# Kernel tuning notes

Hardware: AMD Instinct MI355X
Metric: run time of the kernel (lower is better)

## Reference

```python
import math
import jax, jax.numpy as jnp
from jax import lax
import numpy as np

D_MODEL = 1024
BATCH = 8
SEQ = 2048
DEPTH = 4
DEC_BATCH = 1
DEC_SEQ = 16384

N_Q_HEADS = 8
N_KV_HEADS = 2
Q_PER_KV = N_Q_HEADS // N_KV_HEADS
HEAD_DIM = D_MODEL // N_Q_HEADS
DIFF_DIM = HEAD_DIM // 2
D_FF = 2816
BLOCK_Q = 128
WINDOW = 128
GRID_W = 64
N_BUCKETS = 32
MAX_DISTANCE = 128
ROPE_THETA = 10000.0
EPS = 1e-6
N_SUBLAYERS = 3
N_BRANCH = 3
N_BIAS_HEADS = 2 * N_Q_HEADS
Q_W = N_Q_HEADS * HEAD_DIM
KV_W = N_KV_HEADS * HEAD_DIM
BRANCH_IN = Q_W + 2 * KV_W
W_IN_COLS = N_BRANCH * BRANCH_IN + N_BRANCH * D_MODEL
NEG = -1e30


F32 = jnp.float32


def rms_norm(x, g):
    x32 = x.astype(F32)
    y = x32 * lax.rsqrt(jnp.mean(x32 * x32, axis=-1, keepdims=True) + EPS)
    return (y * g.astype(F32)).astype(x.dtype)


def t5_bucket(rel):
    half = N_BUCKETS // 2
    max_exact = half // 2
    ret = jnp.where(rel > 0, half, 0)
    n = jnp.abs(rel)
    large = max_exact + (jnp.log(jnp.maximum(n, 1).astype(F32) / max_exact)
                         / math.log(MAX_DISTANCE / max_exact) * (half - max_exact)).astype(jnp.int32)
    large = jnp.minimum(large, half - 1)
    return ret + jnp.where(n < max_exact, n, large)


def axial_rope_tables(seq):
    rows = seq // GRID_W
    row = jnp.repeat(jnp.arange(rows), GRID_W).astype(F32)
    col = jnp.tile(jnp.arange(GRID_W), rows).astype(F32)
    nfreq = HEAD_DIM // 4
    inv = ROPE_THETA ** (-jnp.arange(nfreq, dtype=F32) / nfreq)
    ang_r = row[:, None] * inv
    ang_c = col[:, None] * inv
    ang = jnp.concatenate([ang_r, ang_r, ang_c, ang_c], axis=-1)
    return jnp.cos(ang), jnp.sin(ang)


def rotate_half(u):
    u1, u2 = jnp.split(u, 2, axis=-1)
    return jnp.concatenate([-u2, u1], axis=-1)


def apply_axial_rope(x, cos, sin):
    x32 = x.astype(F32)
    xr, xc = jnp.split(x32, 2, axis=-1)
    rot = jnp.concatenate([rotate_half(xr), rotate_half(xc)], axis=-1)
    return (x32 * cos[None, :, None, :] + rot * sin[None, :, None, :]).astype(x.dtype)


def to_blocks(q):
    b, s = q.shape[:2]
    return q.reshape(b, s // BLOCK_Q, BLOCK_Q, N_KV_HEADS, Q_PER_KV, -1).transpose(1, 0, 2, 3, 4, 5)


def from_blocks(o):
    nb, b = o.shape[:2]
    return o.transpose(1, 0, 2, 3, 4, 5).reshape(b, nb * BLOCK_Q, -1)


def axial_rope_attention(q, k, v, cos, sin):
    q = apply_axial_rope(q, cos, sin)
    k = apply_axial_rope(k, cos, sin)
    scale = HEAD_DIM ** -0.5

    def block(qb):
        sc = jnp.einsum('bqgrd,bkgd->bgrqk', qb, k).astype(F32) * scale
        p = jax.nn.softmax(sc, axis=-1).astype(v.dtype)
        return jnp.einsum('bgrqk,bkgd->bqgrd', p, v)

    return from_blocks(lax.map(block, to_blocks(q)))


def sink_window_attention(q, k, v, sink, bias_table):
    b, s = q.shape[:2]
    nb = s // BLOCK_Q
    pad = ((0, 0), (BLOCK_Q, BLOCK_Q), (0, 0), (0, 0))

    def band(t):
        tp = jnp.pad(t, pad).reshape(b, nb + 2, BLOCK_Q, N_KV_HEADS, HEAD_DIM)
        return jnp.concatenate([tp[:, :-2], tp[:, 1:-1], tp[:, 2:]], axis=2)

    kb, vb = band(k), band(v)
    qb = q.reshape(b, nb, BLOCK_Q, N_KV_HEADS, Q_PER_KV, HEAD_DIM)
    i = jnp.arange(BLOCK_Q)
    j = jnp.arange(3 * BLOCK_Q)
    rel = j[None, :] - BLOCK_Q - i[:, None]
    kpos = jnp.arange(nb)[:, None] * BLOCK_Q - BLOCK_Q + j[None, :]
    allowed = (jnp.abs(rel) <= WINDOW)[None] & ((kpos >= 0) & (kpos < s))[:, None, :]
    bias = bias_table[:, :N_Q_HEADS][t5_bucket(rel)]
    bias = bias.transpose(2, 0, 1).reshape(N_KV_HEADS, Q_PER_KV, BLOCK_Q, 3 * BLOCK_Q).astype(F32)
    scale = HEAD_DIM ** -0.5
    sc = jnp.einsum('bnqgrd,bnkgd->bngrqk', qb, kb).astype(F32) * scale + bias
    sc = jnp.where(allowed[None, :, None, None], sc, NEG)
    sink_col = jnp.broadcast_to(sink.astype(F32).reshape(N_KV_HEADS, Q_PER_KV, 1, 1), sc.shape[:-1] + (1,))
    p = jax.nn.softmax(jnp.concatenate([sc, sink_col], axis=-1), axis=-1)[..., :-1].astype(v.dtype)
    o = jnp.einsum('bngrqk,bnkgd->bnqgrd', p, vb)
    return o.reshape(b, s, -1)


def diff_attention(q, k, v, lam, lam_init, g_subln, bias_table):
    b, s = q.shape[:2]
    nb = s // BLOCK_Q
    q1, q2 = jnp.split(q, 2, axis=-1)
    k1, k2 = jnp.split(k, 2, axis=-1)
    scale = DIFF_DIM ** -0.5
    keypos = jnp.arange(s)
    table_c = bias_table[:, N_Q_HEADS:]

    def block(args):
        idx, q1b, q2b = args
        qpos = idx * BLOCK_Q + jnp.arange(BLOCK_Q)
        rel = keypos[None, :] - qpos[:, None]
        bias = table_c[t5_bucket(rel)]
        bias = bias.transpose(2, 0, 1).reshape(N_KV_HEADS, Q_PER_KV, BLOCK_Q, s).astype(F32)
        p1 = jax.nn.softmax(jnp.einsum('bqgrd,bkgd->bgrqk', q1b, k1).astype(F32) * scale + bias, axis=-1)
        p2 = jax.nn.softmax(jnp.einsum('bqgrd,bkgd->bgrqk', q2b, k2).astype(F32) * scale + bias, axis=-1)
        w = (p1 - lam * p2).astype(v.dtype)
        return jnp.einsum('bgrqk,bkgd->bqgrd', w, v)

    o = from_blocks(lax.map(block, (jnp.arange(nb), to_blocks(q1), to_blocks(q2))))
    o = rms_norm(o.reshape(b, s, N_Q_HEADS, HEAD_DIM), g_subln) * (1.0 - lam_init)
    return o.reshape(b, s, -1)


def swiglu(h, w_in_ff, w_out_ff):
    gate, up = jnp.split(h @ w_in_ff, 2, axis=-1)
    return (jax.nn.silu(gate) * up) @ w_out_ff


def trunk(x, c, p):
    b, s, _ = x.shape
    cos, sin = axial_rope_tables(s)
    split_idx = [int(v) for v in np.cumsum([Q_W, KV_W, KV_W] * N_BRANCH)]
    for l in range(DEPTH):
        mod = (jax.nn.silu(c) @ p['w_ada'][l] + p['b_ada'][l]).reshape(b, 3 * N_SUBLAYERS, 1, D_MODEL)

        def modulate(h, jj):
            return rms_norm(h, p['g_norm'][l, jj]) * (1.0 + mod[:, 3 * jj + 1]) + mod[:, 3 * jj]

        x = x + 0.5 * mod[:, 2] * swiglu(modulate(x, 0), p['w_ff_in'][l, 0], p['w_ff_out'][l, 0])

        n = modulate(x, 1)
        qa, ka, va, qb, kb, vb, qc, kc, vc, gates = jnp.split(n @ p['w_in'][l], split_idx, axis=-1)
        hq = (b, s, N_Q_HEADS, HEAD_DIM)
        hk = (b, s, N_KV_HEADS, HEAD_DIM)
        qa = rms_norm(qa.reshape(hq), p['g_qa'][l])
        ka = rms_norm(ka.reshape(hk), p['g_ka'][l])
        out_a = axial_rope_attention(qa, ka, va.reshape(hk), cos, sin)

        qb = rms_norm(qb.reshape(hq), p['g_qb'][l])
        kb = rms_norm(kb.reshape(hk), p['g_kb'][l])
        out_b = sink_window_attention(qb, kb, vb.reshape(hk), p['sink'][l], p['rel_bias'])

        qc = rms_norm(qc.reshape(b, s, N_Q_HEADS, 2, DIFF_DIM), p['g_qc'][l]).reshape(hq)
        kc = rms_norm(kc.reshape(b, s, N_KV_HEADS, 2, DIFF_DIM), p['g_kc'][l]).reshape(hk)
        lam_init = 0.8 - 0.6 * math.exp(-0.3 * l)
        lam = (jnp.exp(jnp.sum(p['lam_q1'][l].astype(F32) * p['lam_k1'][l].astype(F32)))
               - jnp.exp(jnp.sum(p['lam_q2'][l].astype(F32) * p['lam_k2'][l].astype(F32))) + lam_init)
        out_c = diff_attention(qc, kc, vc.reshape(hk), lam, lam_init, p['g_subln'][l], p['rel_bias'])

        g_a, g_b, g_c = jnp.split(jax.nn.sigmoid(gates), N_BRANCH, axis=-1)
        merged = g_a * out_a + g_b * out_b + g_c * out_c
        x = x + mod[:, 5] * (merged @ p['w_o'][l])

        x = x + 0.5 * mod[:, 8] * swiglu(modulate(x, 2), p['w_ff_in'][l, 1], p['w_ff_out'][l, 1])
    return x


def setup_inputs(seed: int = 0) -> dict:
    key = jax.random.key(seed)
    ks = jax.random.split(key, 24)

    def nrm(k, shape, scale):
        return jax.random.normal(k, shape, F32) * scale

    return {
        'x_prompt': nrm(ks[0], (BATCH, SEQ, D_MODEL), 1.0),
        'x_sample': nrm(ks[1], (DEC_BATCH, DEC_SEQ, D_MODEL), 1.0),
        'c_prompt': nrm(ks[2], (BATCH, D_MODEL), 1.0),
        'c_sample': nrm(ks[3], (DEC_BATCH, D_MODEL), 1.0),
        'w_ada': nrm(ks[4], (DEPTH, D_MODEL, 3 * N_SUBLAYERS * D_MODEL), 0.5 * D_MODEL ** -0.5),
        'b_ada': nrm(ks[5], (DEPTH, 3 * N_SUBLAYERS * D_MODEL), 0.02),
        'g_norm': 1.0 + nrm(ks[6], (DEPTH, N_SUBLAYERS, D_MODEL), 0.02),
        'w_ff_in': nrm(ks[7], (DEPTH, 2, D_MODEL, 2 * D_FF), D_MODEL ** -0.5),
        'w_ff_out': nrm(ks[8], (DEPTH, 2, D_FF, D_MODEL), D_FF ** -0.5),
        'w_in': nrm(ks[9], (DEPTH, D_MODEL, W_IN_COLS), D_MODEL ** -0.5),
        'w_o': nrm(ks[10], (DEPTH, D_MODEL, D_MODEL), D_MODEL ** -0.5),
        'g_qa': 1.0 + nrm(ks[11], (DEPTH, HEAD_DIM), 0.02),
        'g_ka': 1.0 + nrm(ks[12], (DEPTH, HEAD_DIM), 0.02),
        'g_qb': 1.0 + nrm(ks[13], (DEPTH, HEAD_DIM), 0.02),
        'g_kb': 1.0 + nrm(ks[14], (DEPTH, HEAD_DIM), 0.02),
        'g_qc': 1.0 + nrm(ks[15], (DEPTH, DIFF_DIM), 0.02),
        'g_kc': 1.0 + nrm(ks[16], (DEPTH, DIFF_DIM), 0.02),
        'sink': nrm(ks[17], (DEPTH, N_Q_HEADS), 0.5),
        'lam_q1': nrm(ks[18], (DEPTH, DIFF_DIM), 0.1),
        'lam_k1': nrm(ks[19], (DEPTH, DIFF_DIM), 0.1),
        'lam_q2': nrm(ks[20], (DEPTH, DIFF_DIM), 0.1),
        'lam_k2': nrm(ks[21], (DEPTH, DIFF_DIM), 0.1),
        'g_subln': 1.0 + nrm(ks[22], (DEPTH, HEAD_DIM), 0.02),
        'rel_bias': nrm(ks[23], (N_BUCKETS, N_BIAS_HEADS), 0.5),
    }


def reference(x_prompt, x_sample, c_prompt, c_sample, w_ada, b_ada, g_norm, w_ff_in, w_ff_out,
              w_in, w_o, g_qa, g_ka, g_qb, g_kb, g_qc, g_kc, sink, lam_q1, lam_k1, lam_q2, lam_k2,
              g_subln, rel_bias):
    params = dict(w_ada=w_ada, b_ada=b_ada, g_norm=g_norm, w_ff_in=w_ff_in, w_ff_out=w_ff_out,
                  w_in=w_in, w_o=w_o, g_qa=g_qa, g_ka=g_ka, g_qb=g_qb, g_kb=g_kb, g_qc=g_qc,
                  g_kc=g_kc, sink=sink, lam_q1=lam_q1, lam_k1=lam_k1, lam_q2=lam_q2, lam_k2=lam_k2,
                  g_subln=g_subln, rel_bias=rel_bias)
    y_prompt = trunk(x_prompt, c_prompt, params)
    y_sample = trunk(x_sample, c_sample, params)
    return (y_prompt, y_sample)
```

## Files before the change

### kernel.hip

```cpp
#include <hip/hip_runtime.h>
#include <hip/hip_bf16.h>
#include <hip/hip_cooperative_groups.h>
#include <cstdio>
#include <cstdint>
#define N_LAUNCH_MODE 1
namespace cg = cooperative_groups;

typedef unsigned short bf16_t;
typedef short bf16x8 __attribute__((ext_vector_type(8)));
typedef short s16x4 __attribute__((ext_vector_type(4)));
typedef float f32x4 __attribute__((ext_vector_type(4)));
typedef float f32x16 __attribute__((ext_vector_type(16)));
typedef unsigned u32x4 __attribute__((ext_vector_type(4)));
typedef unsigned u32x2 __attribute__((ext_vector_type(2)));
#define LAS __attribute__((address_space(3)))

constexpr int T_TOK = 32768, DM = 1024, DFF = 2816, NFF2 = 5632, WINC = 7680, QKVW = 4608, GW = 3072;
constexpr float EPS = 1e-6f, LOG2E = 1.4426950408889634f, NEGBIG = -1e30f;
constexpr size_t WB_FFIN0 = 0, WB_FFIN1 = 11534336, WB_FFOUT0 = 23068672, WB_FFOUT1 = 28835840, WB_WIN = 34603008, WB_WO = 50331648;
constexpr size_t WS_MOD = 52428800, WS_ROPE = 53755904, WS_LUT = 53821440, WS_LAM = 53854208, WS_XN = 53854464;
constexpr size_t WS_QKV = WS_XN + 67108864, WS_GATES = WS_QKV + 301989888, WS_PARK = WS_GATES + 201326592, WS_END = WS_PARK + 67108864;
constexpr size_t WS_BAR = WS_END, WS_END2 = WS_END + 16384;
constexpr int LDS_BYTES = 131072 + 16;

// ... 173 lines not shown
#pragma unroll
                    for (int bj = 0; bj < 2; ++bj) { const f32x4 v0 = acc[ai][bj][m][0], v1 = acc[ai][bj][m][1];
                        u32x4 w; w.x = cvtpk(v0[0], v0[1]); w.y = cvtpk(v0[2], v0[3]); w.z = cvtpk(v1[0], v1[1]); w.w = cvtpk(v1[2], v1[3]);
                        *(u32x4*)(rowp + bj * HALF) = w; } }
        } else {
            const int col0 = (u.pn - 18) * BM + wc * 32 + 8 * fq;
#pragma unroll
            for (int ai = 0; ai < 2; ++ai)
#pragma unroll
                for (int m = 0; m < 4; ++m) { bf16_t* rowp = GATES + (size_t)(row0 + ai * HALF + m * 16) * GW + col0;
#pragma unroll
                    for (int bj = 0; bj < 2; ++bj) { const f32x4 v0 = acc[ai][bj][m][0], v1 = acc[ai][bj][m][1];
                        u32x4 w; w.x = cvtpk(sigm_f(v0[0]), sigm_f(v0[1])); w.y = cvtpk(sigm_f(v0[2]), sigm_f(v0[3])); w.z = cvtpk(sigm_f(v1[0]), sigm_f(v1[1])); w.w = cvtpk(sigm_f(v1[2]), sigm_f(v1[3]));
                        *(u32x4*)(rowp + bj * HALF) = w; } }
        }
    }
};
}

constexpr int LDQK = QKVW;
constexpr int SHM_V = 64 * 128 * 2, SHM_K = 64 * 128 * 2;
constexpr int ATT_WS_OFF = 2 * SHM_V + 2 * SHM_K, ATT_LUT_OFF = ATT_WS_OFF + 8 * 64 * 4;
#define KSWZ(row, colB) ((row) * 256 + ((colB) ^ (((row) & 7) << 4)))
#define SBAR() __builtin_amdgcn_sched_barrier(0)
__device__ __forceinline__ int crow(int r, int hi) { return (r & 3) + 8 * (r >> 2) + 4 * hi; }

template <int MODE>
__device__ __forceinline__ void partialSM(f32x16& p0, f32x16& p1, float& m_reg, float& mn, float& alpha, int relh, int relw_min, int relw_max, const float* lut) {
  if constexpr (MODE == 0) {
    constexpr float SCALE = 0.088388347648318440f, C = SCALE * LOG2E, THR = 8.f;
    float pmax = p0[0];
#pragma unroll
    for (int r = 1; r < 16; ++r) pmax = fmaxf(pmax, p0[r]);
#pragma unroll
    for (int r = 0; r < 16; ++r) pmax = fmaxf(pmax, p1[r]);
    { auto rr = __builtin_amdgcn_permlane32_swap(__float_as_uint(pmax), __float_as_uint(pmax), false, false);
      pmax = fmaxf(__uint_as_float(rr[0]), __uint_as_float(rr[1])); }
    if (__builtin_expect(__all(pmax - m_reg <= THR / SCALE), 1)) { mn = m_reg; alpha = 1.f; }
    else { mn = fmaxf(m_reg, pmax); alpha = __builtin_amdgcn_exp2f((m_reg - mn) * C); m_reg = mn; }
    const float mnC = -mn * C;
#pragma unroll
    for (int r = 0; r < 16; ++r) p0[r] = fmaf(p0[r], C, mnC);
#pragma unroll
    for (int r = 0; r < 16; ++r) p1[r] = fmaf(p1[r], C, mnC);
#pragma unroll
    for (int r = 0; r < 16; ++r) p0[r] = __builtin_amdgcn_exp2f(p0[r]);
  } else {
    constexpr float C = (MODE == 1 ? 0.088388347648318440f : 0.125f) * LOG2E, THR2 = 8.f * LOG2E;
    bool nearT = true; float cfar = 0.f;
    if constexpr (MODE >= 2) {
      if (relw_max <= -128) { nearT = false; cfar = lut[0]; }
      else if (relw_min >= 128) { nearT = false; cfar = lut[258]; }
      if (!nearT) {
        float pmax = p0[0];
#pragma unroll
        for (int r = 1; r < 16; ++r) pmax = fmaxf(pmax, p0[r]);
#pragma unroll
        for (int r = 0; r < 16; ++r) pmax = fmaxf(pmax, p1[r]);
        { auto rr = __builtin_amdgcn_permlane32_swap(__float_as_uint(pmax), __float_as_uint(pmax), false, false);
          pmax = fmaxf(__uint_as_float(rr[0]), __uint_as_float(rr[1])); }
        const float tmax = fmaf(pmax, C, cfar);
        if (__builtin_expect(__all(tmax - m_reg <= THR2), 1)) { mn = m_reg; alpha = 1.f; }
        else { mn = fmaxf(m_reg, tmax); alpha = __builtin_amdgcn_exp2f(m_reg - mn); m_reg = mn; }
        const float off = cfar - mn;
#pragma unroll
        for (int r = 0; r < 16; ++r) p0[r] = fmaf(p0[r], C, off);
#pragma unroll
        for (int r = 0; r < 16; ++r) p1[r] = fmaf(p1[r], C, off);
#pragma unroll
        for (int r = 0; r < 16; ++r) p0[r] = __builtin_amdgcn_exp2f(p0[r]);
        return;
      }
    }
    if (nearT) {
#pragma unroll
      for (int r = 0; r < 16; ++r) { const int i0 = relh + (r & 3) + 8 * (r >> 2);
        const int a0 = min(max(i0, -129), 129) + 129, a1 = min(max(i0 + 32, -129), 129) + 129;
        p0[r] = fmaf(p0[r], C, lut[a0]); p1[r] = fmaf(p1[r], C, lut[a1]); }
    } else {
#pragma unroll
      for (int r = 0; r < 16; ++r) { p0[r] = fmaf(p0[r], C, cfar); p1[r] = fmaf(p1[r], C, cfar); }
    }
    float pmax = p0[0];
#pragma unroll
    for (int r = 1; r < 16; ++r) pmax = fmaxf(pmax, p0[r]);
#pragma unroll
    for (int r = 0; r < 16; ++r) pmax = fmaxf(pmax, p1[r]);
    { auto rr = __builtin_amdgcn_permlane32_swap(__float_as_uint(pmax), __float_as_uint(pmax), false, false);
      pmax = fmaxf(__uint_as_float(rr[0]), __uint_as_float(rr[1])); }
    if (__builtin_expect(__all(pmax - m_reg <= THR2), 1)) { mn = m_reg; alpha = 1.f; }
    else { mn = fmaxf(m_reg, pmax); alpha = __builtin_amdgcn_exp2f(m_reg - mn); m_reg = mn; }
#pragma unroll
    for (int r = 0; r < 16; ++r) p0[r] = __builtin_amdgcn_exp2f(p0[r] - mn);
#pragma unroll
    for (int r = 0; r < 16; ++r) p1[r] = p1[r] - mn;
  }
}
__device__ __forceinline__ void finishSM(f32x16& p0, f32x16& p1, float alpha, float& l_reg, bf16x8& pa0, bf16x8& pa1, bf16x8& pa2, bf16x8& pa3) {
#pragma unroll
  for (int r = 0; r < 16; ++r) p1[r] = __builtin_amdgcn_exp2f(p1[r]);
  float ps = 0;
#pragma unroll
  for (int r = 0; r < 16; ++r) ps += p0[r];
#pragma unroll
  for (int r = 0; r < 16; ++r) ps += p1[r];
  { auto rr = __builtin_amdgcn_permlane32_swap(__float_as_uint(ps), __float_as_uint(ps), false, false);
    ps = __uint_as_float(rr[0]) + __uint_as_float(rr[1]); }
  l_reg = l_reg * alpha + ps;
#define PK4(P, BASE, OUT) do { unsigned a0 = cvtpk(P[BASE + 0], P[BASE + 1]), a1 = cvtpk(P[BASE + 2], P[BASE + 3]);   \
    unsigned b0 = cvtpk(P[BASE + 4], P[BASE + 5]), b1 = cvtpk(P[BASE + 6], P[BASE + 7]);                              \
    auto r0 = __builtin_amdgcn_permlane32_swap(a0, b0, false, false); auto r1 = __builtin_amdgcn_permlane32_swap(a1, b1, false, false); \
    u32x4 w = {r0[0], r1[0], r0[1], r1[1]}; OUT = *reinterpret_cast<bf16x8*>(&w); } while (0)
  PK4(p0, 0, pa0); PK4(p0, 8, pa1); PK4(p1, 0, pa2); PK4(p1, 8, pa3);
#undef PK4
}
template <int ND0, int DOFF>
__device__ __forceinline__ void qkt(f32x16& p0, f32x16& p1, const char* Ks, const bf16x8* qr, int r32, int hi) {
  p0 = f32x16{}; p1 = f32x16{};
#pragma unroll
  for (int d0 = 0; d0 < ND0; ++d0) { const int cb = ((d0 + DOFF) * 16 + hi * 8) * 2;
    bf16x8 b0 = *reinterpret_cast<const bf16x8*>(Ks + KSWZ(r32, cb));
    bf16x8 b1 = *reinterpret_cast<const bf16x8*>(Ks + KSWZ(32 + r32, cb));
    p0 = __builtin_amdgcn_mfma_f32_32x32x16_bf16(b0, qr[d0], p0, 0, 0, 0);
    p1 = __builtin_amdgcn_mfma_f32_32x32x16_bf16(b1, qr[d0], p1, 0, 0, 0); }
}
__device__ __forceinline__ int v_st(int k, int c) { const int kk = (k & ~0xC) | ((k & 4) << 1) | ((k & 8) >> 1); return ((kk >> 3) * 4 + (c >> 5)) * 512 + ((kk & 7) * 32 + (c & 31)) * 2; }
__device__ __forceinline__ int v_rd_base(int lane) { return ((lane & 3) << 3) | (((lane >> 2) & 3) << 6) | (((lane >> 4) & 1) << 5) | (((lane >> 5) & 1) << 8); }
constexpr int v_rd_off(int d0, int ks, int half) { return d0 * 512 + ks * 4096 + half * 2048; }
template <int OFF> __device__ __forceinline__ s16x4 tr_read(int vb) {
  s16x4 r; asm volatile("ds_read_b64_tr_b16 %0, %1 offset:%2" : "=&v"(r) : "v"(vb), "i"(OFF) : "memory"); return r;
}
template <int D0> __device__ __forceinline__ void pv_one(f32x16& od, int vb, bf16x8 pa0, bf16x8 pa1, bf16x8 pa2, bf16x8 pa3) {
  const s16x4 l0 = tr_read<v_rd_off(D0, 0, 0)>(vb), h0 = tr_read<v_rd_off(D0, 0, 1)>(vb), l1 = tr_read<v_rd_off(D0, 1, 0)>(vb), h1 = tr_read<v_rd_off(D0, 1, 1)>(vb);
  const s16x4 l2 = tr_read<v_rd_off(D0, 2, 0)>(vb), h2 = tr_read<v_rd_off(D0, 2, 1)>(vb), l3 = tr_read<v_rd_off(D0, 3, 0)>(vb), h3 = tr_read<v_rd_off(D0, 3, 1)>(vb);
  asm volatile("s_waitcnt lgkmcnt(0)" ::: "memory"); SBAR();
#define PK(L, H) (bf16x8){L[0], L[1], L[2], L[3], H[0], H[1], H[2], H[3]}
  od = __builtin_amdgcn_mfma_f32_32x32x16_bf16(pa0, PK(l0, h0), od, 0, 0, 0);
  od = __builtin_amdgcn_mfma_f32_32x32x16_bf16(pa1, PK(l1, h1), od, 0, 0, 0);
  od = __builtin_amdgcn_mfma_f32_32x32x16_bf16(pa2, PK(l2, h2), od, 0, 0, 0);
  od = __builtin_amdgcn_mfma_f32_32x32x16_bf16(pa3, PK(l3, h3), od, 0, 0, 0);
#undef PK
}
__device__ __forceinline__ void pv_d0(f32x16* o, int vb, bf16x8 pa0, bf16x8 pa1, bf16x8 pa2, bf16x8 pa3) {
  pv_one<0>(o[0], vb, pa0, pa1, pa2, pa3); pv_one<1>(o[1], vb, pa0, pa1, pa2, pa3); pv_one<2>(o[2], vb, pa0, pa1, pa2, pa3); pv_one<3>(o[3], vb, pa0, pa1, pa2, pa3);
}

struct AttnEpi {
  const bf16_t* gate;
  float* park;
  bf16_t* merged;
  const float* gsub;
  float lam, oml;
  float sinkl2;
};

template <int MODE>
__device__ __forceinline__ void attn_body(const bf16_t* __restrict__ Qb, const bf16_t* __restrict__ Kh, const bf16_t* __restrict__ Vh, int NT, int krel0,
                                          char* lds, const float* __restrict__ lutg, const AttnEpi& E) {
  constexpr int ND0 = (MODE < 2) ? 8 : 4, DOFF = (MODE == 3) ? 4 : 0;
  int tid_ = threadIdx.x; asm volatile("" : "+v"(tid_));
  const int tid = tid_, wid = tid >> 6, lane = tid & 63, r32 = lane & 31, hi = lane >> 5;
  char* V_lds = lds; char* K_lds = lds + 2 * SHM_V;
  float* wsm = (float*)(lds + ATT_WS_OFF) + wid * 64; float* li_l = wsm; float* al_l = wsm + 32;
  float* lut = (float*)(lds + ATT_LUT_OFF);
  __syncthreads();
  if constexpr (MODE != 0) { if (tid < 259) lut[tid] = lutg[tid]; }
  float m_reg = -1e30f, l_reg = 0; f32x16 o[4] = {}; bf16x8 qr[ND0];
  const bf16_t* Qw = Qb + (size_t)(wid * 32 + r32) * LDQK + hi * 8;
#pragma unroll
  for (int d0 = 0; d0 < ND0; ++d0) qr[d0] = *reinterpret_cast<const bf16x8*>(Qw + d0 * 16);
  const int sr = tid >> 4, sc = (tid & 15) * 8, vst0 = v_st(sr, sc), vst1 = v_st(32 + sr, sc);
  const int vb0 = (int)(uintptr_t)V_lds + v_rd_base(lane);
  struct { bf16x8 vs0, vs1, ks0, ks1; } sr_[2];
#define SLOAD(i, k0) do { sr_[i].vs0 = *reinterpret_cast<const bf16x8*>(&Vh[(size_t)((k0) + sr) * LDQK + sc]); sr_[i].vs1 = *reinterpret_cast<const bf16x8*>(&Vh[(size_t)((k0) + 32 + sr) * LDQK + sc]); \
    sr_[i].ks0 = *reinterpret_cast<const bf16x8*>(&Kh[(size_t)((k0) + sr) * LDQK + sc]); sr_[i].ks1 = *reinterpret_cast<const bf16x8*>(&Kh[(size_t)((k0) + 32 + sr) * LDQK + sc]); } while (0)
#define SWRITE(b, i) do { *(bf16x8*)(V_lds + (b) * SHM_V + vst0) = sr_[i].vs0;          \
    *(bf16x8*)(V_lds + (b) * SHM_V + vst1) = sr_[i].vs1; int kc = sc * 2;               \
    *(bf16x8*)(K_lds + (b) * SHM_K + KSWZ(sr, kc)) = sr_[i].ks0;                       \
    *(bf16x8*)(K_lds + (b) * SHM_K + KSWZ(32 + sr, kc)) = sr_[i].ks1; } while (0)
#define SWAIT() asm volatile("s_waitcnt vmcnt(4)" ::: "memory")
#define RESC(a) do { if (__any((a) < 1.f)) { if (hi == 0) al_l[r32] = (a); asm volatile("s_waitcnt lgkmcnt(0)" ::: "memory"); \
    _Pragma("unroll") for (int d = 0; d < 4; ++d) _Pragma("unroll") for (int r = 0; r < 16; ++r) o[d][r] *= al_l[crow(r, hi)]; } } while (0)
  const int relq = krel0 - (wid * 32 + r32) + 4 * hi, relwmin = krel0 - (wid * 32 + 31), relwmax = krel0 + 63 - wid * 32;
#define PSM(P0, P1, MN, AL, J) partialSM<MODE>(P0, P1, m_reg, MN, AL, relq + 64 * (J), relwmin + 64 * (J), relwmax + 64 * (J), lut)
  f32x16 pA0, pA1, pB0, pB1; float mnA, mnB, alA, alB; bf16x8 pa0, pa1, pa2, pa3;
  constexpr int SE = 0, SO = 1;
  SLOAD(SE, 0); asm volatile("s_waitcnt vmcnt(0)" ::: "memory"); SWRITE(0, SE); __syncthreads();
  qkt<ND0, DOFF>(pA0, pA1, K_lds, qr, r32, hi); PSM(pA0, pA1, mnA, alA, 0);
  SLOAD(SO, 64); if (2 < NT) SLOAD(SE, 2 * 64);
  SWAIT(); SWRITE(1, SO); __syncthreads();
  for (int j = 1; j + 1 < NT; j += 2) {
    SBAR(); qkt<ND0, DOFF>(pB0, pB1, K_lds + SHM_K, qr, r32, hi);
    finishSM(pA0, pA1, alA, l_reg, pa0, pa1, pa2, pa3); SBAR();
    SLOAD(SO, (j + 2) * 64); SBAR();
    pv_d0(o, vb0, pa0, pa1, pa2, pa3); PSM(pB0, pB1, mnB, alB, j);
    __syncthreads(); SWAIT(); SWRITE(0, SE);
    RESC(alB); __syncthreads();
    SBAR(); qkt<ND0, DOFF>(pA0, pA1, K_lds, qr, r32, hi);
    finishSM(pB0, pB1, alB, l_reg, pa0, pa1, pa2, pa3); SBAR();
    if (j + 3 < NT) SLOAD(SE, (j + 3) * 64); SBAR();
    pv_d0(o, vb0 + SHM_V, pa0, pa1, pa2, pa3); PSM(pA0, pA1, mnA, alA, j + 1);
    __syncthreads(); SWAIT(); SWRITE(1, SO);
    RESC(alA); __syncthreads();
  }
  SBAR(); qkt<ND0, DOFF>(pB0, pB1, K_lds + SHM_K, qr, r32, hi);
  finishSM(pA0, pA1, alA, l_reg, pa0, pa1, pa2, pa3); SBAR();
  pv_d0(o, vb0, pa0, pa1, pa2, pa3); PSM(pB0, pB1, mnB, alB, NT - 1);
  __syncthreads(); RESC(alB);
  finishSM(pB0, pB1, alB, l_reg, pa0, pa1, pa2, pa3); SBAR();
  pv_d0(o, vb0 + SHM_V, pa0, pa1, pa2, pa3);
  if constexpr (MODE == 1) l_reg += __builtin_amdgcn_exp2f(E.sinkl2 - m_reg);
  if (hi == 0) li_l[r32] = l_reg; asm volatile("s_waitcnt lgkmcnt(0)" ::: "memory");
  float rli[16];
#pragma unroll
  for (int r = 0; r < 16; ++r) rli[r] = __builtin_amdgcn_rcpf(li_l[crow(r, hi)]);
  float* pk0 = E.park; float* pk1 = E.park + 64 * 512;
  const int rowb = wid * 32;
  if constexpr (MODE == 0 || MODE == 1) {
#pragma unroll
    for (int r = 0; r < 16; ++r) { const int row = rowb + crow(r, hi);
#pragma unroll
      for (int d0 = 0; d0 < 4; ++d0) { const int idx = (d0 * 16 + r) * 512 + tid;
        const float g = bf2f(E.gate[(size_t)row * GW + d0 * 32 + r32]);
        const float v = o[d0][r] * rli[r] * g;
        if constexpr (MODE == 0) pk0[idx] = v; else pk0[idx] += v; } }
  } else if constexpr (MODE == 2) {
#pragma unroll
    for (int r = 0; r < 16; ++r)
#pragma unroll
      for (int d0 = 0; d0 < 4; ++d0) pk1[(d0 * 16 + r) * 512 + tid] = o[d0][r] * rli[r];
  } else {
    float gs[4];
#pragma unroll
    for (int d0 = 0; d0 < 4; ++d0) gs[d0] = E.gsub[d0 * 32 + r32] * E.oml;
#pragma unroll
    for (int r = 0; r < 16; ++r) { const int row = rowb + crow(r, hi);
      float ss = 0.f;
#pragma unroll
      for (int d0 = 0; d0 < 4; ++d0) { const float c = pk1[(d0 * 16 + r) * 512 + tid] - E.lam * (o[d0][r] * rli[r]); o[d0][r] = c; ss += c * c; }
      ss += __shfl_xor(ss, 1); ss += __shfl_xor(ss, 2); ss += __shfl_xor(ss, 4); ss += __shfl_xor(ss, 8); ss += __shfl_xor(ss, 16);
      const float rs = rsqrtf(ss * (1.f / 128.f) + EPS);
#pragma unroll
      for (int d0 = 0; d0 < 4; ++d0) { const int col = d0 * 32 + r32;
        const float g = bf2f(E.gate[(size_t)row * GW + col]);
        const float y = o[d0][r] * rs * gs[d0] * g + pk0[(d0 * 16 + r) * 512 + tid];
        E.merged[(size_t)row * DM + col] = (bf16_t)(cvtpk(y, y) & 0xffffu); } }
  }
#undef SLOAD
#undef SWRITE
#undef SWAIT
#undef RESC
#undef PSM
}

__device__ __forceinline__ int t5bucket(int rel) {
  const int n = rel < 0 ? -rel : rel;
  const int b = n < 8 ? n : 8 + (n >= 12) + (n >= 16) + (n >= 23) + (n >= 32) + (n >= 46) + (n >= 64) + (n >= 91);
  return b + (rel > 0 ? 16 : 0);
}
__device__ __forceinline__ float wave_sum(float v) {
  v += __shfl_xor(v, 1); v += __shfl_xor(v, 2); v += __shfl_xor(v, 4); v += __shfl_xor(v, 8); v += __shfl_xor(v, 16); v += __shfl_xor(v, 32); return v;
}

__device__ __forceinline__ void phase_setup(const Params& p, unsigned char* shm) {
  int tid_ = threadIdx.x; asm volatile("" : "+v"(tid_)); const int tid = tid_, nb = gridDim.x, bid = blockIdx.x, wid = tid >> 6, lane = tid & 63;
  {
    const float4* s0 = (const float4*)p.in[0]; const float4* s1 = (const float4*)p.in[1]; float4* o = (float4*)p.out;
    const size_t n4 = (size_t)16384 * 1024 / 4;
    for (size_t i = (size_t)bid * 512 + tid; i < 2 * n4; i += (size_t)nb * 512) o[i] = i < n4 ? s0[i] : s1[i - n4];
  }
  {
    float* rope = (float*)(p.ws + WS_ROPE);
    for (int i = bid * 512 + tid; i < 256 * 32; i += nb * 512) { const int pos = i >> 5, f = i & 31;
      const float inv = powf(10000.f, -(float)f / 32.f); const float ang = (float)pos * inv; rope[2 * i] = cosf(ang); rope[2 * i + 1] = sinf(ang); }
    float* lut = (float*)(p.ws + WS_LUT);
    for (int i = bid * 512 + tid; i < 16 * 259; i += nb * 512) { const int hh = i / 259, e = i % 259; int rel = e - 129; float v;
      if (hh < 8) { v = (rel < -128 || rel > 128) ? NEGBIG : p.in[23][t5bucket(rel) * 16 + hh] * LOG2E; }
      else { rel = rel < -128 ? -128 : (rel > 128 ? 128 : rel); v = p.in[23][t5bucket(rel) * 16 + hh] * LOG2E; }
      lut[i] = v; }
    if (bid == 0 && tid < 4) { const int l = tid; float s1 = 0.f, s2 = 0.f;
      for (int i = 0; i < 64; ++i) { s1 += p.in[18][l * 64 + i] * p.in[19][l * 64 + i]; s2 += p.in[20][l * 64 + i] * p.in[21][l * 64 + i]; }
      const float lam_init = 0.8f - 0.6f * expf(-0.3f * (float)l);
      float* lam = (float*)(p.ws + WS_LAM); lam[2 * l] = expf(s1) - expf(s2) + lam_init; lam[2 * l + 1] = 1.f - lam_init; }
  }
  {
    float* sc = (float*)shm; float* red = sc + 9 * 1024;
    for (int i = tid; i < 9 * 1024; i += 512) { const float c = i < 8192 ? p.in[2][i] : p.in[3][i - 8192]; sc[i] = c / (1.f + expf(-c)); }
    __syncthreads();
    float* mod = (float*)(p.ws + WS_MOD);
    for (int task = bid; task < 576; task += nb) {
      const int l = task / 144, j0 = (task % 144) * 64;
      const float* w = p.in[4] + (size_t)l * 1024 * 9216 + j0 + lane;
      float a0 = 0, a1 = 0, a2 = 0, a3 = 0, a4 = 0, a5 = 0, a6 = 0, a7 = 0, a8 = 0;
#pragma unroll 16
      for (int k = wid * 128; k < wid * 128 + 128; ++k) { const float wv = w[(size_t)k * 9216];
        a0 += sc[k] * wv; a1 += sc[1024 + k] * wv; a2 += sc[2048 + k] * wv; a3 += sc[3072 + k] * wv; a4 += sc[4096 + k] * wv;
        a5 += sc[5120 + k] * wv; a6 += sc[6144 + k] * wv; a7 += sc[7168 + k] * wv; a8 += sc[8192 + k] * wv; }
      float* rw = red + wid * 9 * 64 + lane;
      rw[0] = a0; rw[64] = a1; rw[128] = a2; rw[192] = a3; rw[256] = a4; rw[320] = a5; rw[384] = a6; rw[448] = a7; rw[512] = a8;
      __syncthreads();
      for (int i = tid; i < 9 * 64; i += 512) { const int b = i >> 6, ln = i & 63; float s = 0.f;
#pragma unroll
        for (int w8 = 0; w8 < 8; ++w8) s += red[w8 * 9 * 64 + b * 64 + ln];
        mod[((size_t)l * 9 + b) * 9216 + j0 + ln] = s + p.in[5][l * 9216 + j0 + ln]; }
      __syncthreads();
    }
  }
}

__device__ __forceinline__ void phase_convert(const Params& p, int l, unsigned char* shm) {
  float* tile = (float*)shm;
  int tid_ = threadIdx.x; asm volatile("" : "+v"(tid_)); const int tid = tid_;
  for (int q = blockIdx.x; q < 6400; q += gridDim.x) {
    const float* W; bf16_t* Bt; int N, K, k0, n0d, n0s;
    if (q < 2816) { const int i = q / 1408, qq = q % 1408; W = p.in[7] + (size_t)(l * 2 + i) * 1024 * 5632; Bt = (bf16_t*)(p.ws + (i ? WB_FFIN1 : WB_FFIN0)); N = 5632; K = 1024;
      k0 = (qq & 15) * 64; n0d = (qq >> 4) * 64; n0s = ((n0d >> 7) & 1) * 2816 + (n0d >> 8) * 128 + (n0d & 127); }
    else if (q < 4224) { const int i = (q - 2816) / 704, qq = (q - 2816) % 704; W = p.in[8] + (size_t)(l * 2 + i) * 2816 * 1024; Bt = (bf16_t*)(p.ws + (i ? WB_FFOUT1 : WB_FFOUT0)); N = 1024; K = 2816;
      k0 = (qq % 44) * 64; n0d = (qq / 44) * 64; n0s = n0d; }
    else if (q < 6144) { const int qq = q - 4224; W = p.in[9] + (size_t)l * 1024 * 7680; Bt = (bf16_t*)(p.ws + WB_WIN); N = 7680; K = 1024;
      k0 = (qq & 15) * 64; n0d = (qq >> 4) * 64; n0s = n0d; }
    else { const int qq = q - 6144; W = p.in[10] + (size_t)l * 1024 * 1024; Bt = (bf16_t*)(p.ws + WB_WO); N = 1024; K = 1024;
      k0 = (qq & 15) * 64; n0d = (qq >> 4) * 64; n0s = n0d; }
    { const int nl = tid & 63, ks = tid >> 6;
#pragma unroll
      for (int i = 0; i < 8; ++i) { const int k = ks + 8 * i; tile[nl * 65 + k] = W[(size_t)(k0 + k) * N + n0s + nl]; } }
    __syncthreads();
    { const int n = tid >> 3, kc = (tid & 7) * 8; const float* tr = tile + n * 65 + kc;
      u32x4 w; w.x = cvtpk(tr[0], tr[1]); w.y = cvtpk(tr[2], tr[3]); w.z = cvtpk(tr[4], tr[5]); w.w = cvtpk(tr[6], tr[7]);
      *(u32x4*)(Bt + (size_t)(n0d + n) * K + k0 + kc) = w; }
    __syncthreads();
  }
}

__device__ __forceinline__ void phase_norm(const float* __restrict__ x, const float* __restrict__ g, const float* __restrict__ modl, int jj, bf16_t* __restrict__ xn) {
  int tid_ = threadIdx.x; asm volatile("" : "+v"(tid_)); const int tid = tid_, wid = tid >> 6, lane = tid & 63;
  for (int row = (blockIdx.x * 8 + wid) * 2; row < T_TOK; row += gridDim.x * 16) {
    const int bi = row < 16384 ? (row >> 11) : 8;
    const float* shift = modl + (size_t)bi * 9216 + (3 * jj) * 1024; const float* scale = shift + 1024;
    const float4* xr = (const float4*)(x + (size_t)row * DM);
    float4 v[8]; float ss0 = 0.f, ss1 = 0.f;
#pragma unroll
    for (int i = 0; i < 8; ++i) v[i] = xr[lane + 64 * i];
#pragma unroll
    for (int i = 0; i < 4; ++i) { ss0 += v[i].x * v[i].x + v[i].y * v[i].y + v[i].z * v[i].z + v[i].w * v[i].w;
      ss1 += v[4 + i].x * v[4 + i].x + v[4 + i].y * v[4 + i].y + v[4 + i].z * v[4 + i].z + v[4 + i].w * v[4 + i].w; }
    ss0 = wave_sum(ss0); ss1 = wave_sum(ss1);
    const float rs0 = rsqrtf(ss0 * (1.f / 1024.f) + EPS), rs1 = rsqrtf(ss1 * (1.f / 1024.f) + EPS);
#pragma unroll
    for (int i = 0; i < 4; ++i) { const int c4 = lane + 64 * i;
      const float4 gg = ((const float4*)g)[c4], sc = ((const float4*)scale)[c4], sh = ((const float4*)shift)[c4];
      const float m0 = gg.x * (1.f + sc.x), m1 = gg.y * (1.f + sc.y), m2 = gg.z * (1.f + sc.z), m3 = gg.w * (1.f + sc.w);
      u32x2 w; w.x = cvtpk(v[i].x * rs0 * m0 + sh.x, v[i].y * rs0 * m1 + sh.y); w.y = cvtpk(v[i].z * rs0 * m2 + sh.z, v[i].w * rs0 * m3 + sh.w);
      *(u32x2*)(xn + (size_t)row * DM + c4 * 4) = w;
      u32x2 w2; w2.x = cvtpk(v[4 + i].x * rs1 * m0 + sh.x, v[4 + i].y * rs1 * m1 + sh.y); w2.y = cvtpk(v[4 + i].z * rs1 * m2 + sh.z, v[4 + i].w * rs1 * m3 + sh.w);
      *(u32x2*)(xn + (size_t)(row + 1) * DM + c4 * 4) = w2; }
  }
}

__device__ __forceinline__ void phase_qknorm(const Params& p, int l) {
  bf16_t* qkv = (bf16_t*)(p.ws + WS_QKV); const float* rope = (const float*)(p.ws + WS_ROPE);
  int tid_ = threadIdx.x; asm volatile("" : "+v"(tid_)); const int tid = tid_, wid = tid >> 6, lane = tid & 63;
  f32x2 gq[3], gk[3];
  gq[0] = *(const f32x2*)(p.in[11] + l * 128 + 2 * lane); gk[0] = *(const f32x2*)(p.in[12] + l * 128 + 2 * lane);
  gq[1] = *(const f32x2*)(p.in[13] + l * 128 + 2 * lane); gk[1] = *(const f32x2*)(p.in[14] + l * 128 + 2 * lane);
  gq[2] = *(const f32x2*)(p.in[15] + l * 64 + ((2 * lane) & 63)); gk[2] = *(const f32x2*)(p.in[16] + l * 64 + ((2 * lane) & 63));
  const float sg = (lane & 16) ? 1.f : -1.f;
  for (int tok = blockIdx.x * 8 + wid; tok < T_TOK; tok += gridDim.x * 8) {
    unsigned* base = (unsigned*)(qkv + (size_t)tok * QKVW) + lane;
    unsigned u[30];
#pragma unroll
    for (int s = 0; s < 30; ++s) u[s] = base[((s / 10) * 1536 + (s % 10) * 128) / 2];
    const int sp = tok < 16384 ? (tok & 2047) : (tok - 16384);
    const int pos = lane < 32 ? (sp >> 6) : (sp & 63);
    const f32x4 cs = *(const f32x4*)(rope + (size_t)(pos * 32 + ((2 * lane) & 31)) * 2);
#pragma unroll
    for (int s = 0; s < 30; ++s) {
      const int br = s / 10, hs = s % 10;
      float a = bf_lo(u[s]), b = bf_hi(u[s]);
      float ss = a * a + b * b;
      ss += __shfl_xor(ss, 1); ss += __shfl_xor(ss, 2); ss += __shfl_xor(ss, 4); ss += __shfl_xor(ss, 8); ss += __shfl_xor(ss, 16);
      float rs;
      if (br < 2) { ss += __shfl_xor(ss, 32); rs = rsqrtf(ss * (1.f / 128.f) + EPS); }
      else rs = rsqrtf(ss * (1.f / 64.f) + EPS);
      const f32x2 g = hs < 8 ? gq[br] : gk[br];
      a = a * rs * g[0]; b = b * rs * g[1];
      if (br == 0) {
        const float pa = __shfl_xor(a, 16), pb = __shfl_xor(b, 16);
        a = a * cs[0] + sg * pa * cs[1]; b = b * cs[2] + sg * pb * cs[3];
      }
      base[(br * 1536 + hs * 128) / 2] = cvtpk(a, b);
    }
  }
}

__device__ __forceinline__ void phase_attn(const Params& p, int l, unsigned char* shm) {
  const bf16_t* qkv = (const bf16_t*)(p.ws + WS_QKV); const bf16_t* gates = (const bf16_t*)(p.ws + WS_GATES);
  bf16_t* merged = (bf16_t*)(p.ws + WS_XN);
  const float* lutall = (const float*)(p.ws + WS_LUT); const float* lamp = (const float*)(p.ws + WS_LAM);
  AttnEpi E; E.park = (float*)(p.ws + WS_PARK) + (size_t)blockIdx.x * 65536; E.gsub = p.in[22] + l * 128; E.lam = lamp[2 * l]; E.oml = lamp[2 * l + 1];
  for (int it = blockIdx.x; it < 1024; it += gridDim.x) {
    int S, tok0, h, qb;
    if (it < 512) { S = 16384; tok0 = 16384; h = it & 7; qb = it >> 3; }
    else { const int j = it - 512; S = 2048; h = j & 7; qb = (j >> 3) & 7; tok0 = (j >> 6) * 2048; }
    const int g = h >> 2, q0 = qb * 256;
    const bf16_t* rowQ = qkv + (size_t)(tok0 + q0) * QKVW; const bf16_t* seqK = qkv + (size_t)tok0 * QKVW;
    const bf16_t* grow = gates + (size_t)(tok0 + q0) * GW + h * 128;
    E.merged = merged + (size_t)(tok0 + q0) * DM + h * 128; E.sinkl2 = p.in[17][l * 8 + h] * LOG2E;
    E.gate = grow;
    attn_body<0>(rowQ + h * 128, seqK + 1024 + g * 128, seqK + 1280 + g * 128, S / 64, 0, (char*)shm, lutall, E);
    { const int t_lo = max(0, 4 * qb - 2), t_hi = min(S / 64, 4 * qb + 6);
      const bf16_t* kb = seqK + (size_t)t_lo * 64 * QKVW;
      E.gate = grow + 1024;
      attn_body<1>(rowQ + 1536 + h * 128, kb + 2560 + g * 128, kb + 2816 + g * 128, t_hi - t_lo, t_lo * 64 - q0, (char*)shm, lutall + h * 259, E); }
    E.gate = grow + 2048;
    attn_body<2>(rowQ + 3072 + h * 128, seqK + 4096 + g * 128, seqK + 4352 + g * 128, S / 64, -q0, (char*)shm, lutall + (8 + h) * 259, E);
    attn_body<3>(rowQ + 3072 + h * 128 + 64, seqK + 4096 + g * 128, seqK + 4352 + g * 128, S / 64, -q0, (char*)shm, lutall + (8 + h) * 259, E);
  }
}

__device__ __forceinline__ void gsync(cg::grid_group& g) {
  asm volatile("s_waitcnt vmcnt(0) lgkmcnt(0)" ::: "memory");
  g.sync();
  __builtin_amdgcn_fence(__ATOMIC_ACQUIRE, "agent");
  asm volatile("s_waitcnt vmcnt(0)" ::: "memory");
}
#define XB_TMO      128
#define XB_XCNT(j)  (256  + 64 * (j))
#define XB_XSUB(j)  (1280 + 64 * (j))
#define XB_XGEN(j)  (2304 + 64 * (j))
#define XB_TOP      3328
#define XB_TOPGEN   3392
#define XCD_BAR_WORDS 3456
#define XB_SPIN_CAP (1u << 22)
__device__ __forceinline__ unsigned xb_ld(unsigned* p)              { return __hip_atomic_load(p, __ATOMIC_RELAXED, __HIP_MEMORY_SCOPE_AGENT); }
__device__ __forceinline__ unsigned xb_add(unsigned* p, unsigned v) { return __hip_atomic_fetch_add(p, v, __ATOMIC_RELAXED, __HIP_MEMORY_SCOPE_AGENT); }
__device__ __forceinline__ unsigned xb_xcc_id() { return (unsigned)__builtin_amdgcn_s_getreg((3 << 11) | 20) & 0xFu; }
#define XB_SPIN(cond, bar) do { unsigned _sp = 0; while (cond) { __builtin_amdgcn_s_sleep(1); \
    if ((++_sp & 255u) == 0u) { if (xb_ld(&(bar)[XB_TMO])) break; if (_sp > XB_SPIN_CAP) { atomicAdd(&(bar)[XB_TMO], 1u); break; } } } } while (0)
struct XcdBarrier { unsigned* bar; unsigned x; volatile LAS unsigned* st; };
__device__ __forceinline__ XcdBarrier xcd_barrier_post(unsigned* bar, volatile LAS unsigned* st) {
    XcdBarrier b; b.bar = bar; b.x = xb_xcc_id(); b.st = st;
    if (threadIdx.x == 0) (void)xb_add(&bar[XB_XCNT(b.x)], 1u);
    return b;
}
__device__ __forceinline__ void xcd_barrier_complete(unsigned* bar, unsigned x, unsigned& nloc, unsigned& nx) {
    const unsigned G = gridDim.x * gridDim.y * gridDim.z;
    unsigned sum, cnt, mine, sp = 0u;
    for (;;) {
        sum = 0u; cnt = 0u; mine = 0u;
#pragma unroll
        for (unsigned j = 0; j < 16; ++j) { const unsigned c = xb_ld(&bar[XB_XCNT(j)]); sum += c; cnt += (c > 0u) ? 1u : 0u; mine = (j == x) ? c : mine; }
        if (sum == G) break;
        __builtin_amdgcn_s_sleep(1);
        if ((++sp & 255u) == 0u) { if (xb_ld(&bar[XB_TMO])) break; if (sp > XB_SPIN_CAP) { atomicAdd(&bar[XB_TMO], 1u); break; } }
    }
    nloc = mine > 0u ? mine : 1u; nx = cnt > 0u ? cnt : 1u;
}
__device__ __forceinline__ void xcd_barrier(const XcdBarrier& b) {
    asm volatile("s_waitcnt vmcnt(0)" ::: "memory");
    __syncthreads();
    if (threadIdx.x == 0) {
        unsigned* bar = b.bar;
        __builtin_amdgcn_s_waitcnt(0);
        unsigned nloc = b.st[0], nx = b.st[1];
        if (nloc == 0u) { xcd_barrier_complete(bar, b.x, nloc, nx); b.st[0] = nloc; b.st[1] = nx; }
        const unsigned old = xb_add(&bar[XB_XSUB(b.x)], 1u);
        const unsigned gen = old / nloc;
        if (old + 1u == (gen + 1u) * nloc) {
            __builtin_amdgcn_fence(__ATOMIC_RELEASE, "agent");
            asm volatile("s_waitcnt vmcnt(0)" ::: "memory");
            const unsigned og = xb_add(&bar[XB_TOP], 1u);
            const unsigned tg = og / nx;
            if (og + 1u == (tg + 1u) * nx) xb_add(&bar[XB_TOPGEN], 1u);
            else XB_SPIN(xb_ld(&bar[XB_TOPGEN]) == tg, bar);
            __builtin_amdgcn_fence(__ATOMIC_ACQUIRE, "agent");
            xb_add(&bar[XB_XGEN(b.x)], 1u);
            asm volatile("s_waitcnt vmcnt(0)" ::: "memory");
        } else {
            XB_SPIN(xb_ld(&bar[XB_XGEN(b.x)]) == gen, bar);
            __builtin_amdgcn_fence(__ATOMIC_ACQUIRE, "agent");
            asm volatile("s_waitcnt vmcnt(0)" ::: "memory");
        }
    }
    __syncthreads();
}

constexpr int N_PHASES = 45;
__global__ void __launch_bounds__(512) mega_fwd(Params p, int ph_lo, int ph_hi) {
  extern __shared__ __attribute__((aligned(16))) unsigned char shm[];
  cg::grid_group grid = cg::this_grid();
  LAS unsigned char* lds3 = (LAS unsigned char*)shm;
  float* X = p.out;
  bf16_t* XN = (bf16_t*)(p.ws + WS_XN); bf16_t* Hb = (bf16_t*)(p.ws + WS_QKV);
  pg8::StaticOrder S;
  volatile LAS unsigned* xst = (volatile LAS unsigned*)(lds3 + 131072);
  if (threadIdx.x == 0) { xst[0] = 0u; xst[1] = 0u; }
  unsigned* xbar = (unsigned*)(p.ws + WS_BAR);
  XcdBarrier xb; xb.bar = xbar; xb.x = 0u; xb.st = xst;
#pragma unroll 1
  for (int ph = ph_lo; ph < ph_hi; ++ph) {
    if (ph == 0) { if (blockIdx.x == 0) for (int i = threadIdx.x; i < XCD_BAR_WORDS; i += 512) xbar[i] = 0u;
      phase_setup(p, shm); }
    else {
      const int l = (ph - 1) / 11, k = (ph - 1) % 11;
      const float* modl = (const float*)(p.ws + WS_MOD) + (size_t)l * 9 * 9216;
      if (k == 0 || k == 3 || k == 8) {
        if (k == 0) phase_convert(p, l, shm);
        const int jj = k == 0 ? 0 : (k == 3 ? 1 : 2);
        phase_norm(X, p.in[6] + (size_t)(l * 3 + jj) * 1024, modl, jj, XN);
      } else if (k == 1 || k == 9) {
        pg8::Gemm g{XN, (const bf16_t*)(p.ws + (k == 9 ? WB_FFIN1 : WB_FFIN0)), T_TOK, NFF2, DM};
        S.init(T_TOK, NFF2, gridDim.x, blockIdx.x); pg8::EpiSwiGLU E{Hb}; pg8::gemm_phase(lds3, g, S, E);
      } else if (k == 2 || k == 10 || k == 7) {
        const bool wo = (k == 7);
        pg8::Gemm g{wo ? XN : Hb, (const bf16_t*)(p.ws + (wo ? WB_WO : (k == 10 ? WB_FFOUT1 : WB_FFOUT0))), T_TOK, DM, wo ? DM : DFF};
        S.init(T_TOK, DM, gridDim.x, blockIdx.x); pg8::EpiResid E{X, modl + (wo ? 5 : (k == 10 ? 8 : 2)) * 1024, wo ? 1.0f : 0.5f}; pg8::gemm_phase(lds3, g, S, E);
      } else if (k == 4) {
        pg8::Gemm g{XN, (const bf16_t*)(p.ws + WB_WIN), T_TOK, WINC, DM};
        S.init(T_TOK, WINC, gridDim.x, blockIdx.x); pg8::EpiQKV E{(bf16_t*)(p.ws + WS_QKV), (bf16_t*)(p.ws + WS_GATES)}; pg8::gemm_phase(lds3, g, S, E);
      } else if (k == 5) { phase_qknorm(p, l); }
      else { phase_attn(p, l, shm); }
    }
    if (ph + 1 < ph_hi) {
      if (ph == 0) { gsync(grid); xb = xcd_barrier_post(xbar, xst); }
      else xcd_barrier(xb);
    }
  }
}

#ifndef N_LAUNCH_MODE
#define N_LAUNCH_MODE 1
#endif
extern "C" void kernel_launch(void* const* d_in, const int* in_sizes, int n_in, void* d_out, int out_size, void* d_ws, size_t ws_size, hipStream_t stream) {
  static int grid = 0;
  if (grid == 0) {
    if (n_in != 24 || out_size != T_TOK * DM || ws_size < WS_END2) { fprintf(stderr, "kernel_launch: unexpected shapes (n_in %d out %d ws %zu need %zu)\n", n_in, out_size, ws_size, (size_t)WS_END2); grid = -1; return; }
    int dev = 0, cus = 0, per_cu = 0;
    (void)hipGetDevice(&dev); (void)hipDeviceGetAttribute(&cus, hipDeviceAttributeMultiprocessorCount, dev);
    if (hipFuncSetAttribute((const void*)mega_fwd, hipFuncAttributeMaxDynamicSharedMemorySize, LDS_BYTES) != hipSuccess) { fprintf(stderr, "kernel_launch: hipFuncSetAttribute failed\n"); grid = -1; return; }
    if (hipOccupancyMaxActiveBlocksPerMultiprocessor(&per_cu, (const void*)mega_fwd, 512, LDS_BYTES) != hipSuccess || per_cu < 1) { fprintf(stderr, "kernel_launch: occupancy query gave %d\n", per_cu); per_cu = 1; }
    (void)hipGetLastError();
    grid = cus;
  }
  if (grid < 0) return;
  Params p{};
  for (int i = 0; i < 24; ++i) p.in[i] = (const float*)d_in[i];
  p.out = (float*)d_out; p.ws = (unsigned char*)d_ws;
#if N_LAUNCH_MODE == 1
  int lo = 0, hi = N_PHASES;
  void* args[] = {&p, &lo, &hi};
  hipError_t e = hipLaunchCooperativeKernel((const void*)mega_fwd, dim3(grid), dim3(512), args, LDS_BYTES, stream);
  if (e != hipSuccess) fprintf(stderr, "kernel_launch: cooperative launch failed: %s (grid %d)\n", hipGetErrorString(e), grid);
#else
  for (int ph = 0; ph < N_PHASES; ++ph) hipLaunchKernelGGL(mega_fwd, dim3(grid), dim3(512), LDS_BYTES, stream, p, ph, ph + 1);
#endif
}
```

Baseline: 24.09 ms.

## Fuse query RMSNorm and axial rotary into attention Q-register load

Query heads are no longer normalized and rotated in the separate qknorm phase. Each attention variant now loads raw Q into registers, computes its RMS via a permlane32 swap, applies the per-head gain and, for the dense branch, the axial rotary from the rope table. The qknorm phase now touches only the K slices, batching four tokens per wave, which cuts its reads and writes over the qkv buffer. The cost is some extra per-query arithmetic and register pressure at attention start. The barrier-zeroing loop also moves into phase_setup.

```diff
diff --git a/kernel.hip b/kernel.hip
--- a/kernel.hip
+++ b/kernel.hip
@@ -349,6 +349,7 @@
   const float* gsub;
   float lam, oml;
   float sinkl2;
+  const float* gq;
 };
 
 template <int MODE>
@@ -364,8 +365,36 @@
   if constexpr (MODE != 0) { if (tid < 259) lut[tid] = lutg[tid]; }
   float m_reg = -1e30f, l_reg = 0; f32x16 o[4] = {}; bf16x8 qr[ND0];
   const bf16_t* Qw = Qb + (size_t)(wid * 32 + r32) * LDQK + hi * 8;
-#pragma unroll
-  for (int d0 = 0; d0 < ND0; ++d0) qr[d0] = *reinterpret_cast<const bf16x8*>(Qw + d0 * 16);
+  {
+    float qf[ND0][8]; float ss = 0.f;
+#pragma unroll
+    for (int d0 = 0; d0 < ND0; ++d0) { const bf16x8 raw = *reinterpret_cast<const bf16x8*>(Qw + d0 * 16);
+#pragma unroll
+      for (int j = 0; j < 8; ++j) { const float v = __uint_as_float(((unsigned)(unsigned short)raw[j]) << 16); qf[d0][j] = v; ss += v * v; } }
+    { auto rr = __builtin_amdgcn_permlane32_swap(__float_as_uint(ss), __float_as_uint(ss), false, false);
+      ss = __uint_as_float(rr[0]) + __uint_as_float(rr[1]); }
+    const float rs = rsqrtf(ss * (MODE < 2 ? (1.f / 128.f) : (1.f / 64.f)) + EPS);
+#pragma unroll
+    for (int d0 = 0; d0 < ND0; ++d0) { const f32x4 g0 = *(const f32x4*)(E.gq + d0 * 16 + hi * 8), g1 = *(const f32x4*)(E.gq + d0 * 16 + hi * 8 + 4);
+#pragma unroll
+      for (int j = 0; j < 4; ++j) { qf[d0][j] = qf[d0][j] * rs * g0[j]; qf[d0][4 + j] = qf[d0][4 + j] * rs * g1[j]; } }
+    if constexpr (MODE == 0) {
+      const int sp = krel0 + wid * 32 + r32;
+#pragma unroll
+      for (int h = 0; h < 2; ++h) { const int pos = h == 0 ? (sp >> 6) : (sp & 63);
+#pragma unroll
+        for (int a = 0; a < 2; ++a) { const float* tb = lutg + (size_t)(pos * 32 + a * 16 + hi * 8) * 2;
+#pragma unroll
+          for (int jj = 0; jj < 4; ++jj) { const f32x4 cs = *(const f32x4*)(tb + jj * 4);
+#pragma unroll
+            for (int e = 0; e < 2; ++e) { const int j = 2 * jj + e; const float c = cs[2 * e], sn = cs[2 * e + 1];
+              const float x1 = qf[4 * h + a][j], x2 = qf[4 * h + 2 + a][j];
+              qf[4 * h + a][j] = x1 * c - x2 * sn; qf[4 * h + 2 + a][j] = x2 * c + x1 * sn; } } } }
+    }
+#pragma unroll
+    for (int d0 = 0; d0 < ND0; ++d0) { u32x4 w; w.x = cvtpk(qf[d0][0], qf[d0][1]); w.y = cvtpk(qf[d0][2], qf[d0][3]); w.z = cvtpk(qf[d0][4], qf[d0][5]); w.w = cvtpk(qf[d0][6], qf[d0][7]);
+      qr[d0] = *reinterpret_cast<bf16x8*>(&w); }
+  }
   const int sr = tid >> 4, sc = (tid & 15) * 8, vst0 = v_st(sr, sc), vst1 = v_st(32 + sr, sc);
   const int vb0 = (int)(uintptr_t)V_lds + v_rd_base(lane);
   struct { bf16x8 vs0, vs1, ks0, ks1; } sr_[2];
@@ -461,6 +490,7 @@
 
 __device__ __forceinline__ void phase_setup(const Params& p, unsigned char* shm) {
   int tid_ = threadIdx.x; asm volatile("" : "+v"(tid_)); const int tid = tid_, nb = gridDim.x, bid = blockIdx.x, wid = tid >> 6, lane = tid & 63;
+  if (bid == 0) { unsigned* xbar = (unsigned*)(p.ws + WS_BAR); for (int i = tid; i < 3456; i += 512) xbar[i] = 0u; }
   {
     const float4* s0 = (const float4*)p.in[0]; const float4* s1 = (const float4*)p.in[1]; float4* o = (float4*)p.out;
     const size_t n4 = (size_t)16384 * 1024 / 4;
@@ -557,36 +587,33 @@
 __device__ __forceinline__ void phase_qknorm(const Params& p, int l) {
   bf16_t* qkv = (bf16_t*)(p.ws + WS_QKV); const float* rope = (const float*)(p.ws + WS_ROPE);
   int tid_ = threadIdx.x; asm volatile("" : "+v"(tid_)); const int tid = tid_, wid = tid >> 6, lane = tid & 63;
-  f32x2 gq[3], gk[3];
-  gq[0] = *(const f32x2*)(p.in[11] + l * 128 + 2 * lane); gk[0] = *(const f32x2*)(p.in[12] + l * 128 + 2 * lane);
-  gq[1] = *(const f32x2*)(p.in[13] + l * 128 + 2 * lane); gk[1] = *(const f32x2*)(p.in[14] + l * 128 + 2 * lane);
-  gq[2] = *(const f32x2*)(p.in[15] + l * 64 + ((2 * lane) & 63)); gk[2] = *(const f32x2*)(p.in[16] + l * 64 + ((2 * lane) & 63));
+  f32x2 gk[3];
+  gk[0] = *(const f32x2*)(p.in[12] + l * 128 + 2 * lane); gk[1] = *(const f32x2*)(p.in[14] + l * 128 + 2 * lane);
+  gk[2] = *(const f32x2*)(p.in[16] + l * 64 + ((2 * lane) & 63));
   const float sg = (lane & 16) ? 1.f : -1.f;
-  for (int tok = blockIdx.x * 8 + wid; tok < T_TOK; tok += gridDim.x * 8) {
-    unsigned* base = (unsigned*)(qkv + (size_t)tok * QKVW) + lane;
-    unsigned u[30];
-#pragma unroll
-    for (int s = 0; s < 30; ++s) u[s] = base[((s / 10) * 1536 + (s % 10) * 128) / 2];
-    const int sp = tok < 16384 ? (tok & 2047) : (tok - 16384);
-    const int pos = lane < 32 ? (sp >> 6) : (sp & 63);
-    const f32x4 cs = *(const f32x4*)(rope + (size_t)(pos * 32 + ((2 * lane) & 31)) * 2);
-#pragma unroll
-    for (int s = 0; s < 30; ++s) {
-      const int br = s / 10, hs = s % 10;
-      float a = bf_lo(u[s]), b = bf_hi(u[s]);
-      float ss = a * a + b * b;
-      ss += __shfl_xor(ss, 1); ss += __shfl_xor(ss, 2); ss += __shfl_xor(ss, 4); ss += __shfl_xor(ss, 8); ss += __shfl_xor(ss, 16);
-      float rs;
-      if (br < 2) { ss += __shfl_xor(ss, 32); rs = rsqrtf(ss * (1.f / 128.f) + EPS); }
-      else rs = rsqrtf(ss * (1.f / 64.f) + EPS);
-      const f32x2 g = hs < 8 ? gq[br] : gk[br];
-      a = a * rs * g[0]; b = b * rs * g[1];
-      if (br == 0) {
-        const float pa = __shfl_xor(a, 16), pb = __shfl_xor(b, 16);
-        a = a * cs[0] + sg * pa * cs[1]; b = b * cs[2] + sg * pb * cs[3];
-      }
-      base[(br * 1536 + hs * 128) / 2] = cvtpk(a, b);
-    }
+  for (int tok0 = (blockIdx.x * 8 + wid) * 4; tok0 < T_TOK; tok0 += gridDim.x * 32) {
+    unsigned u[4][6];
+#pragma unroll
+    for (int t = 0; t < 4; ++t)
+#pragma unroll
+      for (int s = 0; s < 6; ++s) u[t][s] = ((const unsigned*)(qkv + (size_t)(tok0 + t) * QKVW + (s >> 1) * 1536 + 1024 + (s & 1) * 128))[lane];
+#pragma unroll
+    for (int t = 0; t < 4; ++t) { const int tok = tok0 + t;
+      const int sp = tok < 16384 ? (tok & 2047) : (tok - 16384);
+      const int pos = lane < 32 ? (sp >> 6) : (sp & 63);
+      const f32x4 cs = *(const f32x4*)(rope + (size_t)(pos * 32 + ((2 * lane) & 31)) * 2);
+#pragma unroll
+      for (int s = 0; s < 6; ++s) { const int br = s >> 1;
+        float a = bf_lo(u[t][s]), b = bf_hi(u[t][s]);
+        float ss = a * a + b * b;
+        ss += __shfl_xor(ss, 1); ss += __shfl_xor(ss, 2); ss += __shfl_xor(ss, 4); ss += __shfl_xor(ss, 8); ss += __shfl_xor(ss, 16);
+        float rs;
+        if (br < 2) { ss += __shfl_xor(ss, 32); rs = rsqrtf(ss * (1.f / 128.f) + EPS); }
+        else rs = rsqrtf(ss * (1.f / 64.f) + EPS);
+        a = a * rs * gk[br][0]; b = b * rs * gk[br][1];
+        if (br == 0) { const float pa = __shfl_xor(a, 16), pb = __shfl_xor(b, 16);
+          a = a * cs[0] + sg * pa * cs[1]; b = b * cs[2] + sg * pb * cs[3]; }
+        ((unsigned*)(qkv + (size_t)tok * QKVW + br * 1536 + 1024 + (s & 1) * 128))[lane] = cvtpk(a, b); } }
   }
 }
 
@@ -603,13 +630,13 @@
     const bf16_t* rowQ = qkv + (size_t)(tok0 + q0) * QKVW; const bf16_t* seqK = qkv + (size_t)tok0 * QKVW;
     const bf16_t* grow = gates + (size_t)(tok0 + q0) * GW + h * 128;
     E.merged = merged + (size_t)(tok0 + q0) * DM + h * 128; E.sinkl2 = p.in[17][l * 8 + h] * LOG2E;
-    E.gate = grow;
-    attn_body<0>(rowQ + h * 128, seqK + 1024 + g * 128, seqK + 1280 + g * 128, S / 64, 0, (char*)shm, lutall, E);
+    E.gate = grow; E.gq = p.in[11] + l * 128;
+    attn_body<0>(rowQ + h * 128, seqK + 1024 + g * 128, seqK + 1280 + g * 128, S / 64, q0, (char*)shm, (const float*)(p.ws + WS_ROPE), E);
     { const int t_lo = max(0, 4 * qb - 2), t_hi = min(S / 64, 4 * qb + 6);
       const bf16_t* kb = seqK + (size_t)t_lo * 64 * QKVW;
-      E.gate = grow + 1024;
+      E.gate = grow + 1024; E.gq = p.in[13] + l * 128;
       attn_body<1>(rowQ + 1536 + h * 128, kb + 2560 + g * 128, kb + 2816 + g * 128, t_hi - t_lo, t_lo * 64 - q0, (char*)shm, lutall + h * 259, E); }
-    E.gate = grow + 2048;
+    E.gate = grow + 2048; E.gq = p.in[15] + l * 64;
     attn_body<2>(rowQ + 3072 + h * 128, seqK + 4096 + g * 128, seqK + 4352 + g * 128, S / 64, -q0, (char*)shm, lutall + (8 + h) * 259, E);
     attn_body<3>(rowQ + 3072 + h * 128 + 64, seqK + 4096 + g * 128, seqK + 4352 + g * 128, S / 64, -q0, (char*)shm, lutall + (8 + h) * 259, E);
   }
@@ -696,8 +723,7 @@
   XcdBarrier xb; xb.bar = xbar; xb.x = 0u; xb.st = xst;
 #pragma unroll 1
   for (int ph = ph_lo; ph < ph_hi; ++ph) {
-    if (ph == 0) { if (blockIdx.x == 0) for (int i = threadIdx.x; i < XCD_BAR_WORDS; i += 512) xbar[i] = 0u;
-      phase_setup(p, shm); }
+    if (ph == 0) { phase_setup(p, shm); }
     else {
       const int l = (ph - 1) / 11, k = (ph - 1) % 11;
       const float* modl = (const float*)(p.ws + WS_MOD) + (size_t)l * 9 * 9216;
```

Measured after the change: 23.61 ms. Within noise of the previous version (-2.0%).
